# Kernel tuning notes

Measured on AMD Instinct MI355X. Metric: run time of the kernel, lower is better.

Reference implementation:

```python
"""Hybrid parallel-head-group backbone for a diffusion / flow-matching generator (DEPTH layers).

Inputs:
  x     (BATCH, SEQ, D_MODEL)      noisy latent tokens on a grid: row = t // GRID_W, col = t % GRID_W
  c     (BATCH, D_MODEL)           per-sample conditioning (timestep embedding + pooled condition)
  ctx   (BATCH, CTX_LEN, D_MODEL)  context tokens, an un-noised prefix run through the same layer weights
  c_ctx (D_MODEL,)                 learned modulation vector used for context tokens instead of c
  per-layer weights stacked along a leading DEPTH axis
Output:
  (BATCH, SEQ, D_MODEL) latent stream after the final RMSNorm.

Each layer: adaLN-modulated RMSNorm -> one combined input projection partitioned into four parallel
head groups (GQA attention with QK-RMSNorm and 2-D axial rotary | FNet 2-D Fourier mixing |
short gated depthwise convolution | chunked gMLP spatial gating) -> concatenation -> one output
projection -> gated residual; then adaLN-modulated RMSNorm -> gated MLP with a depthwise
convolution over positions -> gated residual.
"""
import jax
import jax.numpy as jnp
from jax import lax
import numpy as np

D_MODEL = 2048
BATCH = 4
SEQ = 4096
DEPTH = 4

GRID_W = 64
CTX_LEN = 256

HEAD_DIM = 128
N_HEADS = 8
N_KV_HEADS = 2
Q_PER_KV = N_HEADS // N_KV_HEADS
ATTN_W = N_HEADS * HEAD_DIM
KV_W = N_KV_HEADS * HEAD_DIM
Q_BLOCK = 128
ROPE_THETA = 10000.0
ROPE_AXIS_DIM = HEAD_DIM // 2
ATTN_SCALE = HEAD_DIM ** -0.5

FOURIER_GROUPS = 4
FOURIER_W = FOURIER_GROUPS * HEAD_DIM

CONV_GROUPS = 4
CONV_W = CONV_GROUPS * HEAD_DIM
CONV_K = 3

GMLP_GROUPS = 4
GMLP_HEAD = HEAD_DIM
GMLP_W = GMLP_GROUPS * GMLP_HEAD
CHUNK = 128

MIX_W = ATTN_W + FOURIER_W + CONV_W + GMLP_W
SPLIT_SIZES = (ATTN_W, KV_W, KV_W, FOURIER_W, CONV_W, CONV_W, CONV_W, GMLP_W, GMLP_W)
IN_W = sum(SPLIT_SIZES)
SPLIT_POINTS = tuple(int(s) for s in np.cumsum(SPLIT_SIZES)[:-1])
OFF_K = ATTN_W
OFF_V = OFF_K + KV_W
OFF_F = OFF_V + KV_W

D_FF = 5632
FFN_CONV_K = 3

N_MOD = 6
EPS = 1e-6


def rms_norm(x, g):
    xf = x.astype(jnp.float32)
    y = xf * lax.rsqrt(jnp.mean(xf * xf, axis=-1, keepdims=True) + EPS)
    return (y * g.astype(jnp.float32)).astype(x.dtype)


def layer_norm(x, g, b):
    xf = x.astype(jnp.float32)
    xc = xf - jnp.mean(xf, axis=-1, keepdims=True)
    y = xc * lax.rsqrt(jnp.mean(xc * xc, axis=-1, keepdims=True) + EPS)
    return (y * g.astype(jnp.float32) + b.astype(jnp.float32)).astype(x.dtype)


def modulate(h, shift, scale):
    return h * (1 + scale) + shift


def dwconv3(x, w):
    xp = jnp.pad(x, ((0, 0), (1, 1), (0, 0)))
    return xp[:, :-2] * w[0] + xp[:, 1:-1] * w[1] + xp[:, 2:] * w[2]


def axial_rope_tables(rows):
    row = jnp.repeat(jnp.arange(rows, dtype=jnp.float32), GRID_W)
    col = jnp.tile(jnp.arange(GRID_W, dtype=jnp.float32), rows)
    freqs = ROPE_THETA ** (-jnp.arange(0, ROPE_AXIS_DIM, 2, dtype=jnp.float32) / ROPE_AXIS_DIM)
    ang_r = row[:, None] * freqs[None, :]
    ang_c = col[:, None] * freqs[None, :]
    return (jnp.cos(ang_r), jnp.sin(ang_r), jnp.cos(ang_c), jnp.sin(ang_c))


def _rotate(xp, cos, sin):
    half = xp.shape[-1] // 2
    x1, x2 = xp[..., :half], xp[..., half:]
    cos = cos[None, :, None, :].astype(xp.dtype)
    sin = sin[None, :, None, :].astype(xp.dtype)
    return jnp.concatenate([x1 * cos - x2 * sin, x2 * cos + x1 * sin], axis=-1)


def rope_2d(x, tables):
    cos_r, sin_r, cos_c, sin_c = tables
    return jnp.concatenate([_rotate(x[..., :ROPE_AXIS_DIM], cos_r, sin_r),
                            _rotate(x[..., ROPE_AXIS_DIM:], cos_c, sin_c)], axis=-1)


def attn_kv(pk, pv, k_g):
    bsz, n = pk.shape[:2]
    k = rms_norm(pk.reshape(bsz, n, N_KV_HEADS, HEAD_DIM), k_g)
    v = pv.reshape(bsz, n, N_KV_HEADS, HEAD_DIM)
    return k, v


def gqa_attend(q, k, v):
    bsz, nq = q.shape[:2]
    qg = q.reshape(bsz, nq, N_KV_HEADS, Q_PER_KV, HEAD_DIM)
    s = jnp.einsum('bqhgd,bkhd->bhgqk', qg, k).astype(jnp.float32) * ATTN_SCALE
    p = jax.nn.softmax(s, axis=-1).astype(v.dtype)
    o = jnp.einsum('bhgqk,bkhd->bqhgd', p, v)
    return o.reshape(bsz, nq, ATTN_W)


def blocked_attention(q, k_all, v_all):
    bsz, n = q.shape[:2]
    nb = n // Q_BLOCK
    qb = q.reshape(bsz, nb, Q_BLOCK, N_HEADS, HEAD_DIM).swapaxes(0, 1)
    o = lax.map(lambda qq: gqa_attend(qq, k_all, v_all), qb)
    return o.swapaxes(0, 1).reshape(bsz, n, ATTN_W)


def fourier_mix(f):
    bsz, n = f.shape[:2]
    z = f.astype(jnp.float32).reshape(bsz, n, FOURIER_GROUPS, FOURIER_W // FOURIER_GROUPS)
    y = jnp.fft.fft2(z, axes=(1, 3), norm='ortho').real
    return y.reshape(bsz, n, FOURIER_W).astype(f.dtype)


def spatial_gating(pu, pv, ln_g, ln_b, ws, bs):
    u = jax.nn.gelu(pu)
    v = layer_norm(jax.nn.gelu(pv), ln_g, ln_b)
    bsz, n = v.shape[:2]
    vc = v.reshape(bsz, n // CHUNK, CHUNK, GMLP_GROUPS, GMLP_HEAD)
    s = jnp.einsum('gqp,bcpgd->bcqgd', ws, vc) + bs.T[None, None, :, :, None]
    return u * s.reshape(bsz, n, GMLP_W)


def token_mix(h, w_in, q_g, k_g, conv_w, gm_ln_g, gm_ln_b, gm_ws, gm_b, rope, ctx_kv):
    bsz, n = h.shape[:2]
    p = h @ w_in
    pq, pk, pv, pf, pcb, pcc, pch, pgu, pgv = jnp.split(p, SPLIT_POINTS, axis=-1)
    q = rms_norm(pq.reshape(bsz, n, N_HEADS, HEAD_DIM), q_g)
    k, v = attn_kv(pk, pv, k_g)
    if ctx_kv is None:
        attn = gqa_attend(q, k, v)
    else:
        q = rope_2d(q, rope)
        k = rope_2d(k, rope)
        k_all = jnp.concatenate([ctx_kv[0], k], axis=1)
        v_all = jnp.concatenate([ctx_kv[1], v], axis=1)
        attn = blocked_attention(q, k_all, v_all)
    four = fourier_mix(pf)
    conv = pcb * dwconv3(pcc * pch, conv_w)
    gm = spatial_gating(pgu, pgv, gm_ln_g, gm_ln_b, gm_ws, gm_b)
    mix = jnp.concatenate([attn, four, conv, gm], axis=-1)
    return mix, k, v


def conv_ffn(h, w_up, conv_w, conv_b, w_down):
    g, u = jnp.split(h @ w_up, 2, axis=-1)
    return (jax.nn.silu(dwconv3(g, conv_w) + conv_b) * u) @ w_down


def setup_inputs(seed: int = 0) -> dict:
    key = jax.random.key(seed)
    ks = jax.random.split(key, 24)
    f32 = jnp.float32

    def nrm(k, shape, s):
        return jax.random.normal(k, shape, f32) * s

    return {
        'x': nrm(ks[0], (BATCH, SEQ, D_MODEL), 1.0),
        'c': nrm(ks[1], (BATCH, D_MODEL), 1.0),
        'ctx': nrm(ks[2], (BATCH, CTX_LEN, D_MODEL), 1.0),
        'c_ctx': nrm(ks[3], (D_MODEL,), 1.0),
        'w_mod': nrm(ks[4], (DEPTH, D_MODEL, N_MOD * D_MODEL), 0.5 * D_MODEL ** -0.5),
        'b_mod': nrm(ks[5], (DEPTH, N_MOD * D_MODEL), 0.02),
        'norm1_g': 1.0 + nrm(ks[6], (DEPTH, D_MODEL), 0.02),
        'norm2_g': 1.0 + nrm(ks[7], (DEPTH, D_MODEL), 0.02),
        'w_in': nrm(ks[8], (DEPTH, D_MODEL, IN_W), D_MODEL ** -0.5),
        'q_norm_g': 1.0 + nrm(ks[9], (DEPTH, HEAD_DIM), 0.02),
        'k_norm_g': 1.0 + nrm(ks[10], (DEPTH, HEAD_DIM), 0.02),
        'conv_w': nrm(ks[11], (DEPTH, CONV_K, CONV_W), CONV_K ** -0.5),
        'gm_ln_g': 1.0 + nrm(ks[12], (DEPTH, GMLP_W), 0.02),
        'gm_ln_b': nrm(ks[13], (DEPTH, GMLP_W), 0.02),
        'gm_ws': nrm(ks[14], (DEPTH, GMLP_GROUPS, CHUNK, CHUNK), CHUNK ** -0.5),
        'gm_b': 1.0 + nrm(ks[15], (DEPTH, GMLP_GROUPS, CHUNK), 0.1),
        'w_out': nrm(ks[16], (DEPTH, MIX_W, D_MODEL), MIX_W ** -0.5),
        'w_up': nrm(ks[17], (DEPTH, D_MODEL, 2 * D_FF), D_MODEL ** -0.5),
        'ffn_conv_w': nrm(ks[18], (DEPTH, FFN_CONV_K, D_FF), FFN_CONV_K ** -0.5),
        'ffn_conv_b': nrm(ks[19], (DEPTH, D_FF), 0.02),
        'w_down': nrm(ks[20], (DEPTH, D_FF, D_MODEL), D_FF ** -0.5),
        'final_norm_g': 1.0 + nrm(ks[21], (D_MODEL,), 0.02),
    }


def reference(x, c, ctx, c_ctx, w_mod, b_mod, norm1_g, norm2_g, w_in, q_norm_g, k_norm_g,
              conv_w, gm_ln_g, gm_ln_b, gm_ws, gm_b, w_out, w_up, ffn_conv_w, ffn_conv_b,
              w_down, final_norm_g):
    n_lat = x.shape[1]
    rows = n_lat // GRID_W
    rope = axial_rope_tables(rows)
    silu_c = jax.nn.silu(c)
    silu_cc = jax.nn.silu(c_ctx)
    for l in range(DEPTH):
        mod_x = silu_c @ w_mod[l] + b_mod[l]
        mod_c = silu_cc @ w_mod[l] + b_mod[l]
        sh1, sc1, ga1, sh2, sc2, ga2 = jnp.split(mod_x[:, None, :], N_MOD, axis=-1)
        csh1, csc1, cga1, csh2, csc2, cga2 = jnp.split(mod_c, N_MOD, axis=-1)
        hc = modulate(rms_norm(ctx, norm1_g[l]), csh1, csc1)
        hx = modulate(rms_norm(x, norm1_g[l]), sh1, sc1)
        mixer_w = (w_in[l], q_norm_g[l], k_norm_g[l], conv_w[l],
                   gm_ln_g[l], gm_ln_b[l], gm_ws[l], gm_b[l])
        if l < DEPTH - 1:
            mix_c, k_c, v_c = token_mix(hc, *mixer_w, None, None)
            ctx_next = ctx + cga1 * (mix_c @ w_out[l])
            hc2 = modulate(rms_norm(ctx_next, norm2_g[l]), csh2, csc2)
            ctx_next = ctx_next + cga2 * conv_ffn(hc2, w_up[l], ffn_conv_w[l], ffn_conv_b[l], w_down[l])
        else:
            k_c, v_c = attn_kv(hc @ w_in[l][:, OFF_K:OFF_V], hc @ w_in[l][:, OFF_V:OFF_F], k_norm_g[l])
            ctx_next = ctx
        mix_x, _, _ = token_mix(hx, *mixer_w, rope, (k_c, v_c))
        x = x + ga1 * (mix_x @ w_out[l])
        hx2 = modulate(rms_norm(x, norm2_g[l]), sh2, sc2)
        x = x + ga2 * conv_ffn(hx2, w_up[l], ffn_conv_w[l], ffn_conv_b[l], w_down[l])
        ctx = ctx_next
    return rms_norm(x, final_norm_g)
```

## Files before the change

### kernel.hip

```cpp
#include <hip/hip_runtime.h>
#include <cstdio>
#include <cstdint>

#ifndef DUPMASK
#define DUPMASK 0
#endif
#define DUP(k) ((DUPMASK >> (k)) & 1)
#ifndef MK_PER_PHASE
#define MK_PER_PHASE 0
#endif

namespace pg8 {
#define PG8_LAS __attribute__((address_space(3)))
typedef unsigned short bf16_t;
typedef short bf16x8 __attribute__((ext_vector_type(8)));
typedef float f32x4 __attribute__((ext_vector_type(4)));
typedef unsigned u32x4 __attribute__((ext_vector_type(4)));
constexpr int BM = 256, BK = 64, HALF = 128, HTB = HALF * BK * 2, STAGE_BYTES = 8 * HTB, NXCD = 8, WGM = 4;

__host__ __device__ __forceinline__ int lds_byte(int r, int c) { const int st = (r >> 4) * 2 + (c >> 5), rr = r & 15, cc = c & 31, ob = rr * 64 + cc * 2; return st * 1024 + (ob ^ (((ob >> 9) & 1) << 5)); }
__host__ __device__ __forceinline__ void stage_rc(int b, int& R, int& C) { const int st = b / 1024, sb = b % 1024, swz = sb ^ (((sb >> 9) & 1) << 5); R = (st >> 1) * 16 + swz / 64; C = (st & 1) * 32 + (swz % 64) / 2; }
__host__ __device__ __forceinline__ int perm32(int rho) { const int n = rho >> 4, i = rho & 15; return 8 * (i >> 2) + 4 * n + (i & 3); }

struct Unit { int pm, pn, kt0, nkt, split; };
// ... 100 lines not shown
        for (int ai = 0; ai < 2; ++ai)
#pragma unroll
            for (int mm = 0; mm < 4; ++mm) { const int m = ai * HALF + m0 + mm * 16; const int k = 4 * u.pm + (m >> 6) + 64 * (m & 63);
#pragma unroll
                for (int bj = 0; bj < 2; ++bj) { const int n = n0 + bj * HALF; const int b = n >> 9, gd = n & 511;
                    const f32x4 v0 = acc[ai][bj][mm][0] * scale, v1 = acc[ai][bj][mm][1] * scale;
                    u32x4 w; w.x = cvt_pk_bf16(v0[0], v0[1]); w.y = cvt_pk_bf16(v0[2], v0[3]); w.z = cvt_pk_bf16(v1[0], v1[1]); w.w = cvt_pk_bf16(v1[2], v1[3]);
                    *(u32x4*)(MIX + (size_t)(b * 4096 + k) * 2560 + 1024 + gd) = w; } }
    }
};
struct EpiResGate {
    static constexpr bool PERM = false, AFTER_DRAIN = false;
    bf16_t* X; const float* modl; int goff; float* XP; const float* basef;
    __device__ __forceinline__ void operator()(const f32x4 (&acc)[2][2][4][2], const Unit& u, int wr, int wc, int fr, int fq) const {
        typedef unsigned u32x2_ __attribute__((ext_vector_type(2)));
        const int row0 = u.pm * BM + wr * 64 + fr, col0 = u.pn * BM + wc * 32 + 4 * fq;
        const int v = u.pm < 64 ? (u.pm >> 4) : 4;
        const float* gate = modl + (size_t)v * 12288 + goff;
        f32x4 gv[2][2];
#pragma unroll
        for (int bj = 0; bj < 2; ++bj)
#pragma unroll
            for (int n = 0; n < 2; ++n) gv[bj][n] = *(const f32x4*)(gate + col0 + bj * HALF + n * 16);
#pragma unroll
        for (int ai = 0; ai < 2; ++ai)
#pragma unroll
            for (int m = 0; m < 4; ++m) { const size_t ro = (size_t)(row0 + ai * HALF + m * 16) * 2048 + col0;
#pragma unroll
                for (int bj = 0; bj < 2; ++bj)
#pragma unroll
                    for (int n = 0; n < 2; ++n) { const size_t o = ro + bj * HALF + n * 16; const f32x4 d = gv[bj][n] * acc[ai][bj][m][n];
                        if (u.split) *(f32x4*)(XP + ((size_t)(u.kt0 / u.nkt) * 1024 + (row0 + ai * HALF + m * 16 - 16384)) * 2048 + col0 + bj * HALF + n * 16) = d;
                        else { f32x4 b;
                            if (basef) b = *(const f32x4*)(basef + o);
                            else { const u32x2_ w = *(const u32x2_*)(X + o); b = (f32x4){__uint_as_float(w.x << 16), __uint_as_float(w.x & 0xffff0000u), __uint_as_float(w.y << 16), __uint_as_float(w.y & 0xffff0000u)}; }
                            const f32x4 xn = b + d; u32x2_ wo; wo.x = cvt_pk_bf16(xn[0], xn[1]); wo.y = cvt_pk_bf16(xn[2], xn[3]); *(u32x2_*)(X + o) = wo; } } }
    }
};


__device__ __forceinline__ float dpp_ror1(float x)  { return __builtin_bit_cast(float, __builtin_amdgcn_update_dpp(0, __builtin_bit_cast(int, x), 0x121, 0xF, 0xF, false)); }
__device__ __forceinline__ float dpp_ror15(float x) { return __builtin_bit_cast(float, __builtin_amdgcn_update_dpp(0, __builtin_bit_cast(int, x), 0x12F, 0xF, 0xF, false)); }
__device__ __forceinline__ f32x4 ror1v(const f32x4 v)  { return (f32x4){dpp_ror1(v[0]), dpp_ror1(v[1]), dpp_ror1(v[2]), dpp_ror1(v[3])}; }
__device__ __forceinline__ f32x4 ror15v(const f32x4 v) { return (f32x4){dpp_ror15(v[0]), dpp_ror15(v[1]), dpp_ror15(v[2]), dpp_ror15(v[3])}; }
struct EpiUp {
    static constexpr bool PERM = true, AFTER_DRAIN = false;
    bf16_t* ACT; float* EDGE; const float* cw; const float* cb; PG8_LAS float* xl; int dff;
    __device__ __forceinline__ void operator()(const f32x4 (&acc)[2][2][4][2], const Unit& u, int wr, int wc, int fr, int fq) const {
        const int ch0 = u.pn * 128 + wc * 32 + 8 * fq;
        f32x4 w0[2], w1[2], w2[2], bb[2];
#pragma unroll
        for (int n = 0; n < 2; ++n) { w0[n] = *(const f32x4*)(cw + ch0 + 4 * n); w1[n] = *(const f32x4*)(cw + dff + ch0 + 4 * n); w2[n] = *(const f32x4*)(cw + 2 * dff + ch0 + 4 * n); bb[n] = *(const f32x4*)(cb + ch0 + 4 * n); }
#pragma unroll
        for (int ai = 0; ai < 2; ++ai)
#pragma unroll
            for (int n = 0; n < 2; ++n) {
                if (fr == 0)  *(PG8_LAS f32x4*)(xl + ((((wr * 4 + wc) * 2 + ai) * 2 + 0) * 32) + 8 * fq + 4 * n) = acc[ai][0][0][n];
                if (fr == 15) *(PG8_LAS f32x4*)(xl + ((((wr * 4 + wc) * 2 + ai) * 2 + 1) * 32) + 8 * fq + 4 * n) = acc[ai][0][3][n];
            }
        { float* eg = EDGE + (size_t)u.pm * 6 * dff + ch0;
          if (wr == 0 && fr < 2) {
#pragma unroll
              for (int n = 0; n < 2; ++n) { *(f32x4*)(eg + (size_t)fr * dff + 4 * n) = acc[0][0][0][n]; if (fr == 0) *(f32x4*)(eg + (size_t)4 * dff + 4 * n) = acc[0][1][0][n]; } }
          if (wr == 1 && fr >= 14) {
#pragma unroll
              for (int n = 0; n < 2; ++n) { *(f32x4*)(eg + (size_t)(fr - 12) * dff + 4 * n) = acc[1][0][3][n]; if (fr == 15) *(f32x4*)(eg + (size_t)5 * dff + 4 * n) = acc[1][1][3][n]; } }
        }
        asm volatile("s_waitcnt lgkmcnt(0)" ::: "memory"); __builtin_amdgcn_s_barrier(); asm volatile("" ::: "memory");
        f32x4 pe[2][2], ne[2][2];
#pragma unroll
        for (int ai = 0; ai < 2; ++ai)
#pragma unroll
            for (int n = 0; n < 2; ++n) {
                const bool hp = (wr == 1) || (ai == 1), hn = (wr == 0) || (ai == 0);
                const int pai = (wr == 1) ? ai : ai - 1, nai = (wr == 0) ? ai : ai + 1;
                pe[ai][n] = hp ? *(const PG8_LAS f32x4*)(xl + (((((wr ^ 1) * 4 + wc) * 2 + pai) * 2 + 1) * 32) + 8 * fq + 4 * n) : (f32x4){0.f, 0.f, 0.f, 0.f};
                ne[ai][n] = hn ? *(const PG8_LAS f32x4*)(xl + (((((wr ^ 1) * 4 + wc) * 2 + nai) * 2 + 0) * 32) + 8 * fq + 4 * n) : (f32x4){0.f, 0.f, 0.f, 0.f};
            }
        const int row0 = u.pm * BM + wr * 64 + fr;
#pragma unroll
        for (int ai = 0; ai < 2; ++ai)
#pragma unroll
            for (int m = 0; m < 4; ++m) {
                f32x4 o[2];
#pragma unroll
                for (int n = 0; n < 2; ++n) {
                    const f32x4 g = acc[ai][0][m][n], uu = acc[ai][1][m][n];
                    const f32x4 P = ror1v(g), N = ror15v(g);
                    const f32x4 Pm = (m > 0) ? ror1v(acc[ai][0][m > 0 ? m - 1 : 0][n]) : pe[ai][n];
                    const f32x4 Np = (m < 3) ? ror15v(acc[ai][0][m < 3 ? m + 1 : 3][n]) : ne[ai][n];
                    const f32x4 prev = (fr > 0) ? P : Pm, next = (fr < 15) ? N : Np;
                    const f32x4 z = w0[n] * prev + w1[n] * g + w2[n] * next + bb[n];
#pragma unroll
                    for (int j = 0; j < 4; ++j) o[n][j] = z[j] * __builtin_amdgcn_rcpf(1.f + __expf(-z[j])) * uu[j];
                }
                u32x4 w; w.x = cvt_pk_bf16(o[0][0], o[0][1]); w.y = cvt_pk_bf16(o[0][2], o[0][3]); w.z = cvt_pk_bf16(o[1][0], o[1][1]); w.w = cvt_pk_bf16(o[1][2], o[1][3]);
                *(u32x4*)(ACT + (size_t)(row0 + ai * HALF + m * 16) * dff + ch0) = w;
            }
    }
};

template <class Epi, class Sched, bool ALIGN_EPI = false, bool SP2 = false>
__device__ __forceinline__ void gemm_phase(PG8_LAS unsigned char* lds, const Gemm g, const Sched& S, const Epi& E) {
    int tid_ = threadIdx.x; asm volatile("" : "+v"(tid_));
    const int tid = tid_, wid = __builtin_amdgcn_readfirstlane(tid >> 6), lane = tid & 63, wr = wid >> 2, wc = wid & 3, fr = lane & 15, fq = lane >> 4;
    unsigned voffA[2], voffB[2];
#pragma unroll
    for (int i = 0; i < 2; ++i) { int R, C; stage_rc(tid * 16 + i * 8192, R, C); const int Rb = Epi::PERM ? ((R & ~31) + perm32(R & 31)) : R;
        voffA[i] = (unsigned)(R * (g.tiledA ? BK : g.lda) + C) * 2u; voffB[i] = (unsigned)(Rb * (g.tiledB ? BK : g.ldb) + C) * 2u; }
    const size_t kstepA = g.tiledA ? (size_t)BM * BK * 2 : (size_t)(BK * 2), kstepB = g.tiledB ? (size_t)BM * BK * 2 : (size_t)(BK * 2);
    const size_t hstepA = (size_t)HALF * (g.tiledA ? BK : g.lda) * 2, hstepB = (size_t)HALF * (g.tiledB ? BK : g.ldb) * 2;
    const size_t tstepA = g.tiledA ? (size_t)(g.K / BK) * BM * BK * 2 : 2 * hstepA, tstepB = g.tiledB ? (size_t)(g.K / BK) * BM * BK * 2 : 2 * hstepB;
    const unsigned ldsw = (unsigned)wid * 1024u;
    const int aoff = lds_byte(wr * 64 + fr, fq * 8), boff = lds_byte(wc * 32 + fr, fq * 8);
#define PG8_SA(b, h) (((b) * 2 + (h)) * HTB)
#define PG8_SB(b, h) ((4 + (b) * 2 + (h)) * HTB)
#define PG8_STAGE(bufoff, gbase, voff) do { _Pragma("unroll") for (int _i = 0; _i < 2; ++_i) \
        __builtin_amdgcn_global_load_lds((const unsigned*)((const char*)(gbase) + (voff)[_i]), (PG8_LAS unsigned*)(lds + (bufoff) + ldsw + _i * 8192), 16, 0, 0); } while (0)
#define PG8_LDA(dst, b, h) do { _Pragma("unroll") for (int m = 0; m < 4; ++m) _Pragma("unroll") for (int k = 0; k < 2; ++k) dst[m][k] = *(const PG8_LAS bf16x8*)(lds + PG8_SA(b, h) + aoff + m * 2048 + k * 1024); } while (0)
#define PG8_LDB(dst, b, h) do { _Pragma("unroll") for (int n = 0; n < 2; ++n) _Pragma("unroll") for (int k = 0; k < 2; ++k) dst[n][k] = *(const PG8_LAS bf16x8*)(lds + PG8_SB(b, h) + boff + n * 2048 + k * 1024); } while (0)
#define PG8_MMA(ai, bj, At, Bt) do { __builtin_amdgcn_s_setprio(1); _Pragma("unroll") for (int m = 0; m < 4; ++m) _Pragma("unroll") for (int n = 0; n < 2; ++n) _Pragma("unroll") for (int k = 0; k < 2; ++k) \
        acc[ai][bj][m][n] = __builtin_amdgcn_mfma_f32_16x16x32_bf16(Bt[n][k], At[m][k], acc[ai][bj][m][n], 0, 0, 0); __builtin_amdgcn_s_setprio(0); } while (0)
#define PG8_WAIT_V(n) asm volatile("s_waitcnt vmcnt(" #n ")" ::: "memory")
#define PG8_WAIT_L(n) asm volatile("s_waitcnt lgkmcnt(" #n ")" ::: "memory")
#define PG8_BAR __builtin_amdgcn_s_barrier()
#define PG8_SCHED __builtin_amdgcn_sched_barrier(0)
    Unit cur, nxt; int ui = 0;
    if (!S.next(0, cur)) return;
    f32x4 acc[2][2][4][2];
#pragma unroll
    for (int a = 0; a < 2; ++a)
#pragma unroll
        for (int b = 0; b < 2; ++b)
#pragma unroll
            for (int m = 0; m < 4; ++m)
#pragma unroll
                for (int n = 0; n < 2; ++n) acc[a][b][m][n] = (f32x4){0.f, 0.f, 0.f, 0.f};
    bf16x8 At[4][2], B0[2][2], B1[2][2];
    const char* cA = (const char*)g.A + (size_t)cur.pm * tstepA + (size_t)cur.kt0 * kstepA; const char* cB = (const char*)g.Bt + (size_t)cur.pm * g.bpm + (size_t)cur.pn * tstepB + (size_t)cur.kt0 * kstepB;
    int nt = cur.nkt;
    S.a_ready(cur);
    if constexpr (SP2) {
        PG8_STAGE(PG8_SB(0, 0), cB, voffB); PG8_STAGE(PG8_SB(0, 1), cB + hstepB, voffB); PG8_STAGE(PG8_SA(0, 0), cA, voffA); PG8_STAGE(PG8_SA(0, 1), cA + hstepA, voffA);
        if (wr == 1) PG8_BAR;
        PG8_WAIT_V(2); PG8_BAR;
        PG8_STAGE(PG8_SB(1, 0), cB + kstepB, voffB); PG8_STAGE(PG8_SA(1, 0), cA + kstepA, voffA); PG8_STAGE(PG8_SB(1, 1), cB + hstepB + kstepB, voffB);
        PG8_WAIT_V(6); PG8_BAR;
    } else {
        PG8_STAGE(PG8_SB(0, 0), cB, voffB); PG8_STAGE(PG8_SA(0, 0), cA, voffA); PG8_STAGE(PG8_SB(0, 1), cB + hstepB, voffB); PG8_STAGE(PG8_SA(0, 1), cA + hstepA, voffA);
        if (wr == 1) PG8_BAR;
        PG8_WAIT_V(4); PG8_BAR;
        PG8_STAGE(PG8_SB(1, 0), cB + kstepB, voffB); PG8_STAGE(PG8_SA(1, 0), cA + kstepA, voffA); PG8_STAGE(PG8_SB(1, 1), cB + hstepB + kstepB, voffB);
        PG8_WAIT_V(6); PG8_BAR;
    }
    for (;;) {
        const bool has_next = S.next(ui + 1, nxt);
        const char* nA = has_next ? (const char*)g.A + (size_t)nxt.pm * tstepA + (size_t)nxt.kt0 * kstepA : cA; const char* nB = has_next ? (const char*)g.Bt + (size_t)nxt.pm * g.bpm + (size_t)nxt.pn * tstepB + (size_t)nxt.kt0 * kstepB : cB;
        for (int t = 0; t < nt; t += 2) {
            const bool last = (t == nt - 2);
            const char* a1 = cA + (size_t)(t + 1) * kstepA;
            const char* a2 = last ? nA : cA + (size_t)(t + 2) * kstepA; const char* b2 = last ? nB : cB + (size_t)(t + 2) * kstepB;
            const char* a3 = a2 + kstepA; const char* b3 = b2 + kstepB;
            if (last && has_next) S.a_ready(nxt);
            if constexpr (SP2) {
            PG8_LDB(B0, 0, 0); PG8_LDB(B1, 0, 1); PG8_SCHED; PG8_LDA(At, 0, 0); PG8_STAGE(PG8_SA(1, 1), a1 + hstepA, voffA);
            PG8_WAIT_V(8); PG8_WAIT_L(0); PG8_BAR; PG8_MMA(0, 0, At, B0); PG8_MMA(0, 1, At, B1); PG8_BAR; PG8_SCHED;
            PG8_LDA(At, 0, 1); PG8_STAGE(PG8_SB(0, 0), b2, voffB); PG8_STAGE(PG8_SB(0, 1), b2 + hstepB, voffB); PG8_STAGE(PG8_SA(0, 0), a2, voffA);
            PG8_WAIT_V(8); PG8_WAIT_L(0); PG8_BAR; PG8_MMA(1, 0, At, B0); PG8_MMA(1, 1, At, B1); PG8_BAR; PG8_SCHED;
            PG8_LDB(B0, 1, 0); PG8_LDB(B1, 1, 1); PG8_SCHED; PG8_LDA(At, 1, 0); PG8_STAGE(PG8_SA(0, 1), a2 + hstepA, voffA);
            PG8_WAIT_V(8); PG8_WAIT_L(0); PG8_BAR; PG8_MMA(0, 0, At, B0); PG8_MMA(0, 1, At, B1); PG8_BAR; PG8_SCHED;
            PG8_LDA(At, 1, 1); PG8_STAGE(PG8_SB(1, 0), b3, voffB); PG8_STAGE(PG8_SB(1, 1), b3 + hstepB, voffB); PG8_STAGE(PG8_SA(1, 0), a3, voffA);
            PG8_WAIT_V(8); PG8_WAIT_L(0); PG8_BAR; PG8_MMA(1, 0, At, B0); PG8_MMA(1, 1, At, B1); PG8_BAR; PG8_SCHED;
            } else {
            PG8_LDB(B0, 0, 0); PG8_SCHED; PG8_LDA(At, 0, 0); PG8_STAGE(PG8_SA(1, 1), a1 + hstepA, voffA);
            PG8_WAIT_L(8); PG8_BAR; PG8_WAIT_L(0); PG8_MMA(0, 0, At, B0); PG8_BAR; PG8_SCHED;
            PG8_LDB(B1, 0, 1); PG8_STAGE(PG8_SB(0, 0), b2, voffB);
            PG8_BAR; PG8_WAIT_L(0); PG8_MMA(0, 1, At, B1); PG8_BAR;
            PG8_LDA(At, 0, 1); PG8_STAGE(PG8_SA(0, 0), a2, voffA);
            PG8_BAR; PG8_WAIT_L(0); PG8_MMA(1, 0, At, B0); PG8_BAR; PG8_SCHED;
// ... 444 lines not shown
        }
        bf16* F2 = (bf16*)(ws + WS_F256);
        for (int k = F.bx; k < 256; k += F.G) {
            if (F.tid < 64) { const int j0 = F.tid * 8; const int cs = j0 >> 8, t0 = j0 & 255; float x[8];
#pragma unroll
                for (int e = 0; e < 8; ++e) { const int m = (16 * k * (t0 + e) - (cs ? 1024 : 0)) & 4095; const float v = T[m]; x[e] = cs ? -v : v; }
                *(v4u*)(F2 + (size_t)k * 512 + j0) = pack8(x); }
        }
    }
    if (F.bx == 0) {
        f32x2* ROPE = (f32x2*)(ws + WS_ROPE);
        for (int i = F.tid; i < 64 * 32; i += NTHR) { const int pos = i >> 5, ii = i & 31; const float freq = powf(10000.f, -(float)(2 * ii) / 64.f); const float ang = (float)pos * freq;
            ROPE[i] = (f32x2){cosf(ang), sinf(ang)}; }
    }
    __syncthreads();
}

__device__ __forceinline__ void p0b_modreduce(KArgs a) {
    Frame F = make_frame(a);
    const float* MODP = (const float*)(F.ws + WS_MODP); float* MOD = (float*)(F.ws + WS_MOD);
    for (int i = F.bx * NTHR + F.tid; i < DEPTH * 5 * (NMOD / 4); i += F.G * NTHR) {
        const int j4 = i % (NMOD / 4), lv = i / (NMOD / 4), l = lv / 5;
        f32x4 s = *(const f32x4*)(a->in[I_BMOD] + (size_t)l * NMOD + j4 * 4);
#pragma unroll
        for (int ks = 0; ks < 16; ++ks) s += *(const f32x4*)(MODP + ((size_t)ks * (DEPTH * 5) + lv) * NMOD + j4 * 4);
        *(f32x4*)(MOD + (size_t)lv * NMOD + j4 * 4) = s;
    }
}

__device__ __forceinline__ void norm_phase(KArgs a, int M, const float* g, const float* modl, int shoff, int scoff, bool fold, bool lat_in, bool ctx_in) {
    Frame F = make_frame(a);
    bf16* X = (bf16*)(F.ws + WS_X); bf16* H = (bf16*)(F.ws + WS_H); const float* XP = (const float*)(F.ws + WS_XP);
    for (int row = F.gw; row < M; row += F.ngw) {
        const int v = row < ML ? row >> 12 : 4;
        const float* sh = modl + (size_t)v * NMOD + shoff; const float* sc = modl + (size_t)v * NMOD + scoff;
        v2u* xr = (v2u*)(X + (size_t)row * DM) + F.lane;
        f32x4 x[8]; float ss = 0.f;
        if (row < ML ? lat_in : ctx_in) { const f32x4* xs = (const f32x4*)(row < ML ? a->in[I_X] + (size_t)row * DM : a->in[I_CTX] + (size_t)(row - ML) * DM) + F.lane;
#pragma unroll
            for (int j = 0; j < 8; ++j) x[j] = xs[64 * j]; }
        else {
#pragma unroll
            for (int j = 0; j < 8; ++j) { const v2u w = xr[64 * j]; x[j] = (f32x4){bflo(w.x), bfhi(w.x), bflo(w.y), bfhi(w.y)}; } }
        if (fold && row >= ML) {
#pragma unroll
            for (int ks = 0; ks < 4; ++ks) { const f32x4* pr = (const f32x4*)(XP + ((size_t)ks * MC + (row - ML)) * DM) + F.lane;
#pragma unroll
                for (int j = 0; j < 8; ++j) x[j] += pr[64 * j]; }
#pragma unroll
            for (int j = 0; j < 8; ++j) { v2u w; w.x = pk2(x[j].x, x[j].y); w.y = pk2(x[j].z, x[j].w); xr[64 * j] = w; }
        }
#pragma unroll
        for (int j = 0; j < 8; ++j) ss += (x[j].x * x[j].x + x[j].y * x[j].y) + (x[j].z * x[j].z + x[j].w * x[j].w);
        const float rstd = 1.0f / sqrtf(wave_sum(ss) * (1.f / DM) + EPS);
#pragma unroll
        for (int j = 0; j < 8; ++j) { const int col = F.lane * 4 + 256 * j;
            const f32x4 gg = *(const f32x4*)(g + col), s1 = *(const f32x4*)(sc + col), s0 = *(const f32x4*)(sh + col);
            const f32x4 y = x[j] * rstd * gg * (s1 + 1.0f) + s0;
            v2u o; o.x = pk2(y.x, y.y); o.y = pk2(y.z, y.w);
            *(v2u*)(H + (size_t)row * DM + col) = o; }
    }
}

__device__ __forceinline__ void final_norm_phase(KArgs a, const float* g, float* out) {
    Frame F = make_frame(a);
    const bf16* X = (const bf16*)(F.ws + WS_X);
    for (int row = F.gw; row < ML; row += F.ngw) {
        const v2u* xr = (const v2u*)(X + (size_t)row * DM) + F.lane;
        f32x4 x[8]; float ss = 0.f;
#pragma unroll
        for (int j = 0; j < 8; ++j) { const v2u w = xr[64 * j]; x[j] = (f32x4){bflo(w.x), bfhi(w.x), bflo(w.y), bfhi(w.y)}; ss += (x[j].x * x[j].x + x[j].y * x[j].y) + (x[j].z * x[j].z + x[j].w * x[j].w); }
        const float rstd = 1.0f / sqrtf(wave_sum(ss) * (1.f / DM) + EPS);
#pragma unroll
        for (int j = 0; j < 8; ++j) { const int col = F.lane * 4 + 256 * j; const f32x4 gg = *(const f32x4*)(g + col);
            *(f32x4*)(out + (size_t)row * DM + col) = x[j] * rstd * gg; }
    }
}

__device__ __forceinline__ float gelu_fast(float x) { const float y = 1.5957691216057308f * (x + 0.044715f * x * x * x); return x * __builtin_amdgcn_rcpf(1.f + __expf(-y)); }

__device__ __forceinline__ void postA_phase(KArgs a, int l) {
    Frame F = make_frame(a); unsigned char* ws = F.ws;
    const bf16* P = (const bf16*)(ws + WS_P); bf16* MIX = (bf16*)(ws + WS_MIX); bf16* KB = (bf16*)(ws + WS_KB); bf16* VB = (bf16*)(ws + WS_VB);
    bf16* QB = (bf16*)(ws + WS_QB); bf16* V2B = (bf16*)(ws + WS_V2B);
    const f32x4* ROPE4 = (const f32x4*)(ws + WS_ROPE);
    const int lane = F.lane, tid = F.tid;
    {
        const int hl = lane & 15, axis = hl >> 3, i0 = (lane & 3) * 8; const bool first = (lane & 7) < 4;
        float qg8[8], kg8[8], cw0[8], cw1[8], cw2[8], lg8[8], lb8[8];
        { const float* qg = a->in[I_QG] + l * 128 + hl * 8; const float* kg = a->in[I_KG] + l * 128 + hl * 8; const float* cw = a->in[I_CONVW] + (size_t)l * 3 * 512 + lane * 8;
          const float* lng = a->in[I_LNG] + l * 512 + lane * 8; const float* lnb = a->in[I_LNB] + l * 512 + lane * 8;
#pragma unroll
          for (int e = 0; e < 8; ++e) { qg8[e] = qg[e]; kg8[e] = kg[e]; cw0[e] = cw[e]; cw1[e] = cw[512 + e]; cw2[e] = cw[1024 + e]; lg8[e] = lng[e]; lb8[e] = lnb[e]; } }
        for (int row = F.gw; row < MT; row += F.ngw) {
            const bool is_ctx = row >= ML;
            const int b = is_ctx ? (row - ML) >> 8 : row >> 12, p = is_ctx ? (row - ML) & 255 : row & 4095, nseq = is_ctx ? CTXL : SEQ;
            const bool kv_only = is_ctx && (l == DEPTH - 1);
            const bf16* Pr = P + (size_t)row * PW;
            const int kvpos = is_ctx ? p : CTXL + p;
            const v4u rkv = *(const v4u*)(Pr + PK + lane * 8);
            f32x4 c4[4];
            if (!is_ctx) { const int posax = axis ? (p & 63) : (p >> 6);
#pragma unroll
                for (int e = 0; e < 4; ++e) c4[e] = ROPE4[posax * 16 + (i0 >> 1) + e]; }
            {
                float x[8]; unpack8(rkv, x); float ss = 0.f;
#pragma unroll
                for (int e = 0; e < 8; ++e) ss += x[e] * x[e];
                ss += __shfl_xor(ss, 1); ss += __shfl_xor(ss, 2); ss += __shfl_xor(ss, 4); ss += __shfl_xor(ss, 8);
                const float rstd = 1.0f / sqrtf(ss * (1.f / 128.f) + EPS);
                float y[8];
#pragma unroll
                for (int e = 0; e < 8; ++e) y[e] = x[e] * rstd * kg8[e];
                if (!is_ctx) {
#pragma unroll
                    for (int e = 0; e < 8; ++e) { const float pr = __shfl_xor(y[e], 4); const float cs_ = c4[e >> 1][(e & 1) * 2], sn_ = c4[e >> 1][(e & 1) * 2 + 1]; y[e] = first ? y[e] * cs_ - pr * sn_ : y[e] * cs_ + pr * sn_; } }
                if (lane < 32) *(v4u*)(KB + ((size_t)b * SKV + kvpos) * 256 + lane * 8) = pack8(y);
                else *(v4u*)(VB + ((size_t)b * SKV + kvpos) * 256 + (lane - 32) * 8) = rkv;
            }
            if (kv_only) continue;
            const v4u rq0 = *(const v4u*)(Pr + PQ + lane * 8), rq1 = *(const v4u*)(Pr + PQ + 512 + lane * 8);
            const v4u rcb = *(const v4u*)(Pr + PCB + lane * 8), rc0 = *(const v4u*)(Pr + PCC + lane * 8), rh0 = *(const v4u*)(Pr + PCH + lane * 8);
            const bool hp = p > 0, hn = p < nseq - 1;
            const bf16* Pm = hp ? Pr - PW : Pr; const bf16* Pn = hn ? Pr + PW : Pr;
            const v4u rcm = *(const v4u*)(Pm + PCC + lane * 8), rhm = *(const v4u*)(Pm + PCH + lane * 8), rcp = *(const v4u*)(Pn + PCC + lane * 8), rhp = *(const v4u*)(Pn + PCH + lane * 8);
            const v4u rgv = *(const v4u*)(Pr + PGV + lane * 8);
#pragma unroll
            for (int part = 0; part < 2; ++part) {
                float x[8]; unpack8(part ? rq1 : rq0, x); float ss = 0.f;
#pragma unroll
                for (int e = 0; e < 8; ++e) ss += x[e] * x[e];
                ss += __shfl_xor(ss, 1); ss += __shfl_xor(ss, 2); ss += __shfl_xor(ss, 4); ss += __shfl_xor(ss, 8);
                const float rstd = 1.0f / sqrtf(ss * (1.f / 128.f) + EPS);
                float y[8];
#pragma unroll
                for (int e = 0; e < 8; ++e) y[e] = x[e] * rstd * qg8[e];
                if (!is_ctx) {
#pragma unroll
                    for (int e = 0; e < 8; ++e) { const float pr = __shfl_xor(y[e], 4); const float cs_ = c4[e >> 1][(e & 1) * 2], sn_ = c4[e >> 1][(e & 1) * 2 + 1]; y[e] = first ? y[e] * cs_ - pr * sn_ : y[e] * cs_ + pr * sn_; } }
                *(v4u*)(QB + (size_t)row * 1024 + part * 512 + lane * 8) = pack8(y);
            }
            {
                float cb[8], c0[8], h0[8], cm[8], hm[8], cp[8], hq[8], o[8];
                unpack8(rcb, cb); unpack8(rc0, c0); unpack8(rh0, h0); unpack8(rcm, cm); unpack8(rhm, hm); unpack8(rcp, cp); unpack8(rhp, hq);
                const float fp = hp ? 1.f : 0.f, fn = hn ? 1.f : 0.f;
#pragma unroll
                for (int e = 0; e < 8; ++e) o[e] = cb[e] * (cw0[e] * fp * (cm[e] * hm[e]) + cw1[e] * (c0[e] * h0[e]) + cw2[e] * fn * (cp[e] * hq[e]));
                *(v4u*)(MIX + (size_t)row * MIXW + MX_CONV + lane * 8) = pack8(o);
            }
            {
                float t[8]; unpack8(rgv, t);
                float s = 0.f;
#pragma unroll
                for (int e = 0; e < 8; ++e) { t[e] = gelu_fast(t[e]); s += t[e]; }
                const float mean = wave_sum(s) * (1.f / 512.f);
                float q = 0.f;
#pragma unroll
                for (int e = 0; e < 8; ++e) { t[e] -= mean; q += t[e] * t[e]; }
                const float rstd = 1.0f / sqrtf(wave_sum(q) * (1.f / 512.f) + EPS);
#pragma unroll
                for (int e = 0; e < 8; ++e) t[e] = t[e] * rstd * lg8[e] + lb8[e];
                *(v4u*)(V2B + (size_t)row * 512 + lane * 8) = pack8(t);
            }
        }
    }
    {
        LAS unsigned* tb = (LAS unsigned*)F.lds;
        bf16* S1 = (bf16*)(ws + WS_T1T);
        for (int un = F.bx; un < 512; un += F.G) {
            const int ab = un >> 6, b = (un >> 4) & 3, slab = un & 15;
            const size_t rowb = (size_t)b * SEQ + (size_t)ab * 512;
#pragma unroll
            for (int it = 0; it < 4; ++it) {
                const int idx = tid + it * NTHR; const int j = idx & 3, c = (idx >> 2) & 63, c8 = idx >> 8;
                const bf16* src0 = P + (rowb + (size_t)(2 * j) * 64 + c) * PW + PFA + slab * 64 + c8 * 8;
                const v4u r0 = *(const v4u*)src0, r1 = *(const v4u*)(src0 + (size_t)64 * PW);
                const unsigned a0[4] = {r0.x, r0.y, r0.z, r0.w}, a1[4] = {r1.x, r1.y, r1.z, r1.w};
#pragma unroll
                for (int w = 0; w < 4; ++w) {
                    tb[((c8 * 8 + 2 * w) * 64 + c) * 4 + j]     = (a0[w] & 0xffffu) | (a1[w] << 16);
                    tb[((c8 * 8 + 2 * w + 1) * 64 + c) * 4 + j] = (a0[w] >> 16) | (a1[w] & 0xffff0000u);
                }
            }
            __syncthreads();
#pragma unroll
            for (int it = 0; it < 8; ++it) {
                const int idx = tid + it * NTHR; const int c = idx & 63, col = idx >> 6;
                const v4u o = *(const LAS v4u*)(tb + (col * 64 + c) * 4);
                const int gcol = slab * 64 + col, ri = gcol >> 9, n = b * 512 + (gcol & 511);
                *(v4u*)(S1 + ((((size_t)n * 32 + (c & 31)) * 2 + (c >> 5)) * 2 + ri) * 64 + ab * 8) = o;
            }
            __syncthreads();
        }
    }
    if (l < DEPTH - 1) {
        LAS unsigned* tb = (LAS unsigned*)F.lds;
        for (int un = F.bx; un < 32; un += F.G) {
            const int chc = un >> 2, slab = un & 3;
            const int b = chc >> 1, p0 = (chc & 1) * 128;
            const int row0 = ML + b * CTXL + p0;
            bf16* T1 = (bf16*)(ws + WS_T1TC);
#pragma unroll
            for (int it = 0; it < 4; ++it) {
                const int q = tid + it * NTHR;
                const int c8 = ((q >> 6) & 3) * 8 + (q & 7), rp = (q >> 8) * 8 + ((q >> 3) & 7);
                const v4u r0 = *(const v4u*)(P + (size_t)(row0 + 2 * rp) * PW + PFA + slab * 256 + c8 * 8);
                const v4u r1 = *(const v4u*)(P + (size_t)(row0 + 2 * rp + 1) * PW + PFA + slab * 256 + c8 * 8);
                const unsigned a0[4] = {r0.x, r0.y, r0.z, r0.w}, a1[4] = {r1.x, r1.y, r1.z, r1.w};
#pragma unroll
                for (int w = 0; w < 4; ++w) {
                    tb[(c8 * 8 + 2 * w) * 65 + rp]     = (a0[w] & 0xffffu) | (a1[w] << 16);
                    tb[(c8 * 8 + 2 * w + 1) * 65 + rp] = (a0[w] >> 16) | (a1[w] & 0xffff0000u);
                }
            }
            __syncthreads();
#pragma unroll
            for (int it = 0; it < 8; ++it) {
                const int idx = tid + it * NTHR; const int cc = idx >> 4, t8 = idx & 15;
                v4u o; o.x = tb[cc * 65 + t8 * 4]; o.y = tb[cc * 65 + t8 * 4 + 1]; o.z = tb[cc * 65 + t8 * 4 + 2]; o.w = tb[cc * 65 + t8 * 4 + 3];
                const int col = slab * 256 + cc, csn = col >> 9, gd = col & 511;
                *(v4u*)(T1 + (size_t)(b * 512 + gd) * 512 + csn * CTXL + p0 + t8 * 8) = o;
            }
            __syncthreads();
        }
    }
}

__device__ __forceinline__ void gate_phase(KArgs a, int l, int wg0, int nwg, int u_lo, int u_hi) {
    Frame F = make_frame(a); unsigned char* ws = F.ws;
    F.bx -= wg0; if (F.bx < 0 || F.bx >= nwg) return;
    const bf16* P = (const bf16*)(ws + WS_P); const bf16* V2B = (const bf16*)(ws + WS_V2B); bf16* MIX = (bf16*)(ws + WS_MIX);
    const float* gws = a->in[I_GMWS] + (size_t)l * 4 * 128 * 128; const float* gmb = a->in[I_GMB] + l * 4 * 128;
    const int tid = F.tid, lane = F.lane, r32 = lane & 31, hi = lane >> 5, gsel = F.wave >> 2, qb = F.wave & 3;
    for (int un = u_lo + F.bx; un < u_hi; un += nwg) {
        const int ch = un >> 1, gp = un & 1;
        const bool is_ctx = ch >= 128;
        const int b = is_ctx ? (ch - 128) >> 1 : ch >> 5;
        const int p0 = is_ctx ? ((ch - 128) & 1) * 128 : (ch & 31) * 128;
        const int row0 = is_ctx ? ML + b * CTXL + p0 : b * SEQ + p0;
#pragma unroll
        for (int it = 0; it < 8; ++it) { const int idx = tid + it * NTHR; const int gi = idx >> 11, pp = (idx >> 4) & 127, c8 = idx & 15;
            const v4u v = *(const v4u*)(V2B + (size_t)(row0 + pp) * 512 + (2 * gp + gi) * 128 + c8 * 8);
            *(LAS v4u*)(F.lds + (gi * 2 + (pp >> 6)) * 16384 + att::v_st(pp & 63, c8 * 8)) = v; }
        __syncthreads();
        const int g = 2 * gp + gsel;
        att::f32x16 o[4] = {};
#pragma unroll
        for (int kt = 0; kt < 2; ++kt) {
            const float* wrow = gws + ((size_t)g * 128 + 32 * qb + r32) * 128 + 64 * kt + 8 * hi;
            att::bf16x8 pa[4];
#pragma unroll
            for (int ks = 0; ks < 4; ++ks) { const f32x4 w0 = *(const f32x4*)(wrow + 16 * ks), w1 = *(const f32x4*)(wrow + 16 * ks + 4);
                v4u w; w.x = pk2(w0.x, w0.y); w.y = pk2(w0.z, w0.w); w.z = pk2(w1.x, w1.y); w.w = pk2(w1.z, w1.w); pa[ks] = *reinterpret_cast<att::bf16x8*>(&w); }
            const int vb = (int)(unsigned)(uintptr_t)(F.lds + (gsel * 2 + kt) * 16384) + att::v_rd_base(lane);
            att::pv_d0(o, vb, pa[0], pa[1], pa[2], pa[3]);
        }
#pragma unroll
        for (int r = 0; r < 16; ++r) { const int q = 32 * qb + att::crow(r, hi); const float bias = gmb[g * 128 + q];
            const bf16* up = P + (size_t)(row0 + q) * PW + PGU + g * 128 + r32; bf16* mp = MIX + (size_t)(row0 + q) * MIXW + MX_GM + g * 128 + r32;
#pragma unroll
            for (int d0 = 0; d0 < 4; ++d0) { const float u = gelu_fast(__uint_as_float((unsigned)up[d0 * 32] << 16)); const float val = u * (o[d0][r] + bias); mp[d0 * 32] = (bf16)(pk2(val, val) & 0xffffu); } }
        __syncthreads();
    }
}

__device__ __forceinline__ void act_fix_phase(KArgs a, int l, int M) {
    Frame F = make_frame(a);
    const float* EDGE = (const float*)(F.ws + WS_EDGE); bf16* ACT = (bf16*)(F.ws + WS_ACT);
    const float* cw = a->in[I_FCW] + (size_t)l * 3 * DFF; const float* cb = a->in[I_FCB] + (size_t)l * DFF;
    constexpr int CG = DFF / 4;
    const int total = (M / 256) * 2 * CG;
    for (int idx = F.bx * NTHR + F.tid; idx < total; idx += F.G * NTHR) {
        const int c0 = (idx % CG) * 4, pw = idx / CG, which = pw & 1, pm = pw >> 1;
        const bool first = pm >= 64 || (pm & 15) == 0, last = pm >= 64 || (pm & 15) == 15;
        const float* e = EDGE + (size_t)pm * 6 * DFF + c0;
        f32x4 prev, cur, next, uu; const f32x4 zero = (f32x4){0.f, 0.f, 0.f, 0.f};
        if (which == 0) { prev = first ? zero : *(const f32x4*)(e - (size_t)6 * DFF + (size_t)3 * DFF); cur = *(const f32x4*)e; next = *(const f32x4*)(e + DFF); uu = *(const f32x4*)(e + (size_t)4 * DFF); }
        else { prev = *(const f32x4*)(e + (size_t)2 * DFF); cur = *(const f32x4*)(e + (size_t)3 * DFF); next = last ? zero : *(const f32x4*)(e + (size_t)6 * DFF); uu = *(const f32x4*)(e + (size_t)5 * DFF); }
        const f32x4 z = *(const f32x4*)(cw + c0) * prev + *(const f32x4*)(cw + DFF + c0) * cur + *(const f32x4*)(cw + 2 * DFF + c0) * next + *(const f32x4*)(cb + c0);
        float o[4];
#pragma unroll
        for (int j = 0; j < 4; ++j) o[j] = z[j] * __builtin_amdgcn_rcpf(1.f + __expf(-z[j])) * uu[j];
        v2u w; w.x = pk2(o[0], o[1]); w.y = pk2(o[2], o[3]);
        *(v2u*)(ACT + (size_t)(pm * 256 + (which ? 255 : 0)) * DFF + c0) = w;
    }
}

constexpr int PH_P0A = 0, PH_P0B = 1, PH_L0 = 2, PH_PER_LAYER = 10, PH_FINAL = PH_L0 + DEPTH * PH_PER_LAYER, N_PHASES = PH_FINAL + 1;

__device__ __forceinline__ void gemm_in_phase(KArgs a, int l) {
    unsigned char* ws = a->ws; extern __shared__ __attribute__((aligned(16))) unsigned char lds_[];
    pg8::Gemm g{(const bf16*)(ws + WS_H), (const bf16*)(ws + WS_WIN) + (size_t)l * PW * DM, MT, PW, DM, DM, DM, 0, 0, 1};
    pg8::StaticOrder S; S.init(MT, PW, gridDim.x, blockIdx.x, DM);
    pg8::EpiBf16 E{(bf16*)(ws + WS_P), PW};
    pg8::gemm_phase<pg8::EpiBf16, pg8::StaticOrder, true, true>((LAS unsigned char*)lds_, g, S, E);
}
__device__ __forceinline__ void gemm_in_probe(KArgs a, int l) {
    unsigned char* ws = a->ws; extern __shared__ __attribute__((aligned(16))) unsigned char lds_[];
    pg8::Gemm g{(const bf16*)(ws + WS_H), (const bf16*)(ws + WS_WIN) + (size_t)l * PW * DM, MT, PW, DM, DM, DM, 0, 0, 1};
    pg8::StaticOrder S; S.init(MT, PW, gridDim.x, blockIdx.x, DM);
    pg8::EpiNone E{};
    pg8::gemm_phase<pg8::EpiNone, pg8::StaticOrder, true, true>((LAS unsigned char*)lds_, g, S, E);
}
__device__ __forceinline__ void gemm_up_phase(KArgs a, int l, int M2) {
    unsigned char* ws = a->ws; extern __shared__ __attribute__((aligned(16))) unsigned char lds_[];
    pg8::Gemm g{(const bf16*)(ws + WS_H), (const bf16*)(ws + WS_WUP) + (size_t)l * UPW * DM, M2, UPW, DM, DM, DM, 0, 0, 1};
    pg8::StaticOrder S; S.init(M2, UPW, gridDim.x, blockIdx.x, DM);
    pg8::EpiUp E{(bf16*)(ws + WS_ACT), (float*)(ws + WS_EDGE), a->in[I_FCW] + (size_t)l * 3 * DFF, a->in[I_FCB] + (size_t)l * DFF, (LAS float*)((LAS unsigned char*)lds_ + XL_OFF), DFF};
    pg8::gemm_phase<pg8::EpiUp, pg8::StaticOrder, true, true>((LAS unsigned char*)lds_, g, S, E);
}
__device__ __forceinline__ void gemm_out_phase(KArgs a, int l, int M2) {
    unsigned char* ws = a->ws; extern __shared__ __attribute__((aligned(16))) unsigned char lds_[];
    pg8::Gemm g{(const bf16*)(ws + WS_MIX), (const bf16*)(ws + WS_WOUT) + (size_t)l * DM * MIXW, M2, DM, MIXW, MIXW, MIXW, 0, 0, 1};
    pg8::SplitOrder S; S.init(ML, (M2 - ML) / 256, DM, gridDim.x, blockIdx.x, MIXW);
    pg8::EpiResGate E{(bf16*)(ws + WS_X), (const float*)(ws + WS_MOD) + (size_t)l * 5 * NMOD, 2 * DM, (float*)(ws + WS_XP), l == 0 ? a->in[I_X] : (const float*)nullptr};
    pg8::gemm_phase<pg8::EpiResGate, pg8::SplitOrder, true, true>((LAS unsigned char*)lds_, g, S, E);
}
__device__ __forceinline__ void gemm_down_phase(KArgs a, int l, int M2) {
    unsigned char* ws = a->ws; extern __shared__ __attribute__((aligned(16))) unsigned char lds_[];
    pg8::Gemm g{(const bf16*)(ws + WS_ACT), (const bf16*)(ws + WS_WDN) + (size_t)l * DM * DFF, M2, DM, DFF, DFF, DFF, 0, 0, 1};
    pg8::SplitOrder S; S.init(ML, (M2 - ML) / 256, DM, gridDim.x, blockIdx.x, DFF);
    pg8::EpiResGate E{(bf16*)(ws + WS_X), (const float*)(ws + WS_MOD) + (size_t)l * 5 * NMOD, 5 * DM, (float*)(ws + WS_XP), (const float*)nullptr};
    pg8::gemm_phase<pg8::EpiResGate, pg8::SplitOrder, true, true>((LAS unsigned char*)lds_, g, S, E);
}
__device__ __forceinline__ void attn_phase(KArgs a, int l, int part, int wg0) {
    unsigned char* ws = a->ws; extern __shared__ __attribute__((aligned(16))) unsigned char lds_[];
    const bf16* QB = (const bf16*)(ws + WS_QB); const bf16* KB = (const bf16*)(ws + WS_KB); const bf16* VB = (const bf16*)(ws + WS_VB); bf16* MIX = (bf16*)(ws + WS_MIX);
    const int G = gridDim.x, bx = blockIdx.x;
    const int xcd = bx & 7, wq = bx >> 3;
    const int ulo = part ? 512 + ((bx - wg0 + G) % G) : bx, uhi = part ? ((l < DEPTH - 1) ? 544 : 0) : 512;
    for (int u = ulo; u < uhi; u += G) {
        int b, h, kvh, qrow, seq;
        if (u < 512) { const int i = u / G; const int j = (G == 256) ? wq + 32 * i : (u >> 3), x = (G == 256) ? xcd : (u & 7);
            b = x >> 1; kvh = x & 1; h = kvh * 4 + (j >> 4); qrow = b * SEQ + (j & 15) * 256; seq = SKV; }
        else { const int c = u - 512; b = c >> 3; h = c & 7; kvh = h >> 2; qrow = ML + b * CTXL; seq = CTXL; }
        att::attn_dense_body(QB + (size_t)qrow * 1024 + h * 128, KB + (size_t)b * SKV * 256 + kvh * 128, VB + (size_t)b * SKV * 256 + kvh * 128,
                             MIX + (size_t)qrow * MIXW + MX_ATT + h * 128, seq, (char*)lds_);
    }
}
__device__ __forceinline__ void dft1_phase(KArgs a, int l) {
    unsigned char* ws = a->ws; extern __shared__ __attribute__((aligned(16))) unsigned char lds_[];
    pg8::Gemm g{(const bf16*)(ws + WS_A1), (const bf16*)(ws + WS_T1T), 256, 65536, 256, 256, 256, 0};
    pg8::StaticOrder S; S.init(256, 65536, gridDim.x, blockIdx.x, 256);
    pg8::EpiS1 E{(bf16*)(ws + WS_S2IN)};
// ... 89 lines not shown
```

Before: 8.862 ms.

## Use DPP fmac for FFN conv stencil and precompute gMLP gelu gate

The FFN depthwise-conv epilogue replaces the separate row-rotate shuffles and FMAs with inline v_fmac_f32_dpp instructions, which fuse the neighbour lane shifts into the multiply-adds. The SiLU gating is rewritten as batched exp2/rcp loops. Separately, the gelu of the gMLP gate half is now computed in postA, where it is written to a new UB buffer, so gate_phase reads precomputed values instead of running gelu on strided P loads. This adds a write and a read of a 512-wide bf16 buffer per row, and it depends on a WS_UB workspace region whose definition is not visible here.

After: 8.710 ms. No clear change (-1.7%).

```diff
diff --git a/kernel.hip b/kernel.hip
--- a/kernel.hip
+++ b/kernel.hip
@@ -206,19 +206,41 @@
         for (int ai = 0; ai < 2; ++ai)
 #pragma unroll
             for (int m = 0; m < 4; ++m) {
-                f32x4 o[2];
+                float z[8], t[8];
 #pragma unroll
                 for (int n = 0; n < 2; ++n) {
-                    const f32x4 g = acc[ai][0][m][n], uu = acc[ai][1][m][n];
-                    const f32x4 P = ror1v(g), N = ror15v(g);
-                    const f32x4 Pm = (m > 0) ? ror1v(acc[ai][0][m > 0 ? m - 1 : 0][n]) : pe[ai][n];
-                    const f32x4 Np = (m < 3) ? ror15v(acc[ai][0][m < 3 ? m + 1 : 3][n]) : ne[ai][n];
-                    const f32x4 prev = (fr > 0) ? P : Pm, next = (fr < 15) ? N : Np;
-                    const f32x4 z = w0[n] * prev + w1[n] * g + w2[n] * next + bb[n];
-#pragma unroll
-                    for (int j = 0; j < 4; ++j) o[n][j] = z[j] * __builtin_amdgcn_rcpf(1.f + __expf(-z[j])) * uu[j];
+                    const f32x4 g = acc[ai][0][m][n];
+                    const f32x4 gp = (m > 0) ? acc[ai][0][m > 0 ? m - 1 : 0][n] : pe[ai][n];
+                    const f32x4 gn = (m < 3) ? acc[ai][0][m < 3 ? m + 1 : 3][n] : ne[ai][n];
+                    const f32x4 zz = w1[n] * g + bb[n];
+#pragma unroll
+                    for (int j = 0; j < 4; ++j) { float zj = zz[j];
+                        if ((m == 0 || m == 3) && n == 0 && j == 0)
+                            asm("s_nop 1\n\t"
+                                "v_fmac_f32_dpp %0, %1, %4 row_shr:1 row_mask:0xf bank_mask:0xf\n\t"
+                                "v_fmac_f32_dpp %0, %2, %4 row_shl:15 row_mask:0xf bank_mask:0xf\n\t"
+                                "v_fmac_f32_dpp %0, %1, %5 row_shl:1 row_mask:0xf bank_mask:0xf\n\t"
+                                "v_fmac_f32_dpp %0, %3, %5 row_shr:15 row_mask:0xf bank_mask:0xf"
+                                : "+v"(zj) : "v"(g[j]), "v"(gp[j]), "v"(gn[j]), "v"(w0[n][j]), "v"(w2[n][j]));
+                        else
+                            asm("v_fmac_f32_dpp %0, %1, %4 row_shr:1 row_mask:0xf bank_mask:0xf\n\t"
+                                "v_fmac_f32_dpp %0, %2, %4 row_shl:15 row_mask:0xf bank_mask:0xf\n\t"
+                                "v_fmac_f32_dpp %0, %1, %5 row_shl:1 row_mask:0xf bank_mask:0xf\n\t"
+                                "v_fmac_f32_dpp %0, %3, %5 row_shr:15 row_mask:0xf bank_mask:0xf"
+                                : "+v"(zj) : "v"(g[j]), "v"(gp[j]), "v"(gn[j]), "v"(w0[n][j]), "v"(w2[n][j]));
+                        z[n * 4 + j] = zj; }
                 }
-                u32x4 w; w.x = cvt_pk_bf16(o[0][0], o[0][1]); w.y = cvt_pk_bf16(o[0][2], o[0][3]); w.z = cvt_pk_bf16(o[1][0], o[1][1]); w.w = cvt_pk_bf16(o[1][2], o[1][3]);
+#pragma unroll
+                for (int i = 0; i < 8; ++i) t[i] = -1.4426950408889634f * z[i];
+#pragma unroll
+                for (int i = 0; i < 8; ++i) t[i] = __builtin_amdgcn_exp2f(t[i]);
+#pragma unroll
+                for (int i = 0; i < 8; ++i) t[i] = 1.f + t[i];
+#pragma unroll
+                for (int i = 0; i < 8; ++i) t[i] = __builtin_amdgcn_rcpf(t[i]);
+#pragma unroll
+                for (int i = 0; i < 8; ++i) t[i] = z[i] * t[i] * acc[ai][1][m][i >> 2][i & 3];
+                u32x4 w; w.x = cvt_pk_bf16(t[0], t[1]); w.y = cvt_pk_bf16(t[2], t[3]); w.z = cvt_pk_bf16(t[4], t[5]); w.w = cvt_pk_bf16(t[6], t[7]);
                 *(u32x4*)(ACT + (size_t)(row0 + ai * HALF + m * 16) * dff + ch0) = w;
             }
     }
@@ -829,7 +851,7 @@
 __device__ __forceinline__ void postA_phase(KArgs a, int l) {
     Frame F = make_frame(a); unsigned char* ws = F.ws;
     const bf16* P = (const bf16*)(ws + WS_P); bf16* MIX = (bf16*)(ws + WS_MIX); bf16* KB = (bf16*)(ws + WS_KB); bf16* VB = (bf16*)(ws + WS_VB);
-    bf16* QB = (bf16*)(ws + WS_QB); bf16* V2B = (bf16*)(ws + WS_V2B);
+    bf16* QB = (bf16*)(ws + WS_QB); bf16* UB = (bf16*)(ws + WS_UB); bf16* V2B = (bf16*)(ws + WS_V2B);
     const f32x4* ROPE4 = (const f32x4*)(ws + WS_ROPE);
     const int lane = F.lane, tid = F.tid;
     {
@@ -871,7 +893,7 @@
             const bool hp = p > 0, hn = p < nseq - 1;
             const bf16* Pm = hp ? Pr - PW : Pr; const bf16* Pn = hn ? Pr + PW : Pr;
             const v4u rcm = *(const v4u*)(Pm + PCC + lane * 8), rhm = *(const v4u*)(Pm + PCH + lane * 8), rcp = *(const v4u*)(Pn + PCC + lane * 8), rhp = *(const v4u*)(Pn + PCH + lane * 8);
-            const v4u rgv = *(const v4u*)(Pr + PGV + lane * 8);
+            const v4u rgu = *(const v4u*)(Pr + PGU + lane * 8), rgv = *(const v4u*)(Pr + PGV + lane * 8);
 #pragma unroll
             for (int part = 0; part < 2; ++part) {
                 float x[8]; unpack8(part ? rq1 : rq0, x); float ss = 0.f;
@@ -896,10 +918,10 @@
                 *(v4u*)(MIX + (size_t)row * MIXW + MX_CONV + lane * 8) = pack8(o);
             }
             {
-                float t[8]; unpack8(rgv, t);
+                float u[8], t[8]; unpack8(rgu, u); unpack8(rgv, t);
                 float s = 0.f;
 #pragma unroll
-                for (int e = 0; e < 8; ++e) { t[e] = gelu_fast(t[e]); s += t[e]; }
+                for (int e = 0; e < 8; ++e) { u[e] = gelu_fast(u[e]); t[e] = gelu_fast(t[e]); s += t[e]; }
                 const float mean = wave_sum(s) * (1.f / 512.f);
                 float q = 0.f;
 #pragma unroll
@@ -907,7 +929,7 @@
                 const float rstd = 1.0f / sqrtf(wave_sum(q) * (1.f / 512.f) + EPS);
 #pragma unroll
                 for (int e = 0; e < 8; ++e) t[e] = t[e] * rstd * lg8[e] + lb8[e];
-                *(v4u*)(V2B + (size_t)row * 512 + lane * 8) = pack8(t);
+                *(v4u*)(UB + (size_t)row * 512 + lane * 8) = pack8(u); *(v4u*)(V2B + (size_t)row * 512 + lane * 8) = pack8(t);
             }
         }
     }
@@ -976,7 +998,7 @@
 __device__ __forceinline__ void gate_phase(KArgs a, int l, int wg0, int nwg, int u_lo, int u_hi) {
     Frame F = make_frame(a); unsigned char* ws = F.ws;
     F.bx -= wg0; if (F.bx < 0 || F.bx >= nwg) return;
-    const bf16* P = (const bf16*)(ws + WS_P); const bf16* V2B = (const bf16*)(ws + WS_V2B); bf16* MIX = (bf16*)(ws + WS_MIX);
+    const bf16* UB = (const bf16*)(ws + WS_UB); const bf16* V2B = (const bf16*)(ws + WS_V2B); bf16* MIX = (bf16*)(ws + WS_MIX);
     const float* gws = a->in[I_GMWS] + (size_t)l * 4 * 128 * 128; const float* gmb = a->in[I_GMB] + l * 4 * 128;
     const int tid = F.tid, lane = F.lane, r32 = lane & 31, hi = lane >> 5, gsel = F.wave >> 2, qb = F.wave & 3;
     for (int un = u_lo + F.bx; un < u_hi; un += nwg) {
@@ -1004,9 +1026,9 @@
         }
 #pragma unroll
         for (int r = 0; r < 16; ++r) { const int q = 32 * qb + att::crow(r, hi); const float bias = gmb[g * 128 + q];
-            const bf16* up = P + (size_t)(row0 + q) * PW + PGU + g * 128 + r32; bf16* mp = MIX + (size_t)(row0 + q) * MIXW + MX_GM + g * 128 + r32;
-#pragma unroll
-            for (int d0 = 0; d0 < 4; ++d0) { const float u = gelu_fast(__uint_as_float((unsigned)up[d0 * 32] << 16)); const float val = u * (o[d0][r] + bias); mp[d0 * 32] = (bf16)(pk2(val, val) & 0xffffu); } }
+            const bf16* up = UB + (size_t)(row0 + q) * 512 + g * 128 + r32; bf16* mp = MIX + (size_t)(row0 + q) * MIXW + MX_GM + g * 128 + r32;
+#pragma unroll
+            for (int d0 = 0; d0 < 4; ++d0) { const float u = __uint_as_float((unsigned)up[d0 * 32] << 16); const float val = u * (o[d0][r] + bias); mp[d0 * 32] = (bf16)(pk2(val, val) & 0xffffu); } }
         __syncthreads();
     }
 }
```
